# Kernel tuning notes

Hardware: AMD Instinct MI355X
Metric: run time of the kernel (lower is better)

Reference implementation:

```python
"""Hybrid diffusion / flow-matching backbone layer over latent tokens (one trunk layer).

Two parallel token mixers (multi-head latent attention with low-rank KV and a
decoupled 2-D rotary key; differential attention with a learned lambda) read the
same adaLN-modulated input through ONE combined input projection. Each branch
has a Mamba-style SiLU gate path, is projected to D_MODEL, the two branches are
merged with per-channel sigmoid gates (Griffin-style), then one output
projection. Post-LayerNorm with DeepNorm residual scaling. Context tokens form
an un-noised prefix through the same weights (modulated by c_ctx, reading only
context); latent queries attend in one softmax to all latent + all context keys.

Inputs:  x (BATCH, SEQ, D_MODEL), c (BATCH, D_MODEL), ctx (BATCH, CTX_LEN, D_MODEL),
         c_ctx (D_MODEL,), plus per-layer weights stacked along a leading DEPTH axis.
Output:  latent stream (BATCH, SEQ, D_MODEL).
"""
import math
import jax, jax.numpy as jnp
from jax import lax
import numpy as np

D_MODEL = 1024
BATCH = 8
SEQ = 8192
DEPTH = 1

CTX_LEN = 256
GRID_W = 64
ROPE_THETA = 10000.0
Q_BLOCK = 128
LN_EPS = 1e-5
RMS_EPS = 1e-6
SUBLN_EPS = 1e-5

MLA_HEADS = 8
MLA_NOPE = 64
MLA_ROPE = 32
MLA_V = 64
MLA_Q_LORA = 384
MLA_KV_LORA = 256
MLA_WIDTH = MLA_HEADS * MLA_V
MLA_SCALE = (MLA_NOPE + MLA_ROPE) ** -0.5

DIFF_HEADS = 4
DIFF_HD = 64
DIFF_WIDTH = DIFF_HEADS * 2 * DIFF_HD
DIFF_SCALE = DIFF_HD ** -0.5

IN_SPLITS = (
    MLA_Q_LORA,
    MLA_KV_LORA,
    MLA_ROPE,
    MLA_WIDTH,
    DIFF_WIDTH,
    DIFF_WIDTH,
    DIFF_WIDTH,
    DIFF_WIDTH,
    2 * D_MODEL,
)
N_IN = sum(IN_SPLITS)
IN_OFFSETS = tuple(int(o) for o in np.cumsum(IN_SPLITS)[:-1])

ALPHA = (2 * DEPTH) ** 0.25
BETA = (8 * DEPTH) ** -0.25


def _rms_norm(x, w, eps):
    x32 = x.astype(jnp.float32)
    y = x32 * lax.rsqrt(jnp.mean(x32 * x32, axis=-1, keepdims=True) + eps)
    return y.astype(x.dtype) * w


def _layer_norm(x, g, b):
    x32 = x.astype(jnp.float32)
    mu = jnp.mean(x32, axis=-1, keepdims=True)
    var = jnp.mean(jnp.square(x32 - mu), axis=-1, keepdims=True)
    return ((x32 - mu) * lax.rsqrt(var + LN_EPS)).astype(x.dtype) * g + b


def _rope_1d(x, pos):
    half = x.shape[-1] // 2
    inv = ROPE_THETA ** (-jnp.arange(half, dtype=jnp.float32) / half)
    ang = pos[:, None] * inv[None, :]
    cos = jnp.cos(ang).astype(x.dtype)
    sin = jnp.sin(ang).astype(x.dtype)
    x1, x2 = x[..., :half], x[..., half:]
    return jnp.concatenate([x1 * cos - x2 * sin, x1 * sin + x2 * cos], axis=-1)


def _rope_2d(x, row, col):
    half = x.shape[-1] // 2
    return jnp.concatenate([_rope_1d(x[..., :half], row), _rope_1d(x[..., half:], col)], axis=-1)


def _blockwise(fn, qs):
    b, h, s, _ = qs[0].shape
    blocks = tuple(q.reshape(b, h, s // Q_BLOCK, Q_BLOCK, q.shape[-1]).transpose(2, 0, 1, 3, 4) for q in qs)
    out = lax.map(lambda qb: fn(*qb), blocks)
    n = out.shape[0]
    return out.transpose(1, 2, 0, 3, 4).reshape(b, h, n * Q_BLOCK, out.shape[-1])


def _softmax_attend(q, k, v, scale):
    s = jnp.einsum('bhqd,bhkd->bhqk', q, k).astype(jnp.float32) * scale
    p = jax.nn.softmax(s, axis=-1).astype(v.dtype)
    return jnp.einsum('bhqk,bhkd->bhqd', p, v)


def _diff_attend(q1, q2, k1, k2, v, lam, scale):
    s1 = jnp.einsum('bhqd,bhkd->bhqk', q1, k1).astype(jnp.float32) * scale
    s2 = jnp.einsum('bhqd,bhkd->bhqk', q2, k2).astype(jnp.float32) * scale
    p = jax.nn.softmax(s1, axis=-1) - lam * jax.nn.softmax(s2, axis=-1)
    return jnp.einsum('bhqk,bhkd->bhqd', p.astype(v.dtype), v)


def _branch_inputs(p, q_norm, kv_norm, w_uq, w_ukv, row, col):
    """Per-group transforms on the combined projection p (B, S, N_IN).
    row/col None -> context tokens (no position)."""
    c_q, c_kv, k_r, gate_a, dq, dk, dv, gate_d, merge = jnp.split(p, IN_OFFSETS, axis=-1)
    b, s, _ = p.shape
    q = jnp.einsum('bsr,rhd->bhsd', _rms_norm(c_q, q_norm, RMS_EPS),
                   w_uq.reshape(MLA_Q_LORA, MLA_HEADS, MLA_NOPE + MLA_ROPE))
    kv = jnp.einsum('bsr,rhd->bhsd', _rms_norm(c_kv, kv_norm, RMS_EPS),
                    w_ukv.reshape(MLA_KV_LORA, MLA_HEADS, MLA_NOPE + MLA_V))
    q_nope, q_rope = q[..., :MLA_NOPE], q[..., MLA_NOPE:]
    k_nope, v_mla = kv[..., :MLA_NOPE], kv[..., MLA_NOPE:]
    k_r = k_r[:, None]
    dq = dq.reshape(b, s, DIFF_HEADS, 2, DIFF_HD).transpose(0, 2, 3, 1, 4)
    dk = dk.reshape(b, s, DIFF_HEADS, 2, DIFF_HD).transpose(0, 2, 3, 1, 4)
    dv = dv.reshape(b, s, DIFF_HEADS, 2 * DIFF_HD).transpose(0, 2, 1, 3)
    if row is not None:
        q_rope = _rope_2d(q_rope, row, col)
        k_r = _rope_2d(k_r, row, col)
        dq = _rope_2d(dq, row, col)
        dk = _rope_2d(dk, row, col)
    q_mla = jnp.concatenate([q_nope, q_rope], axis=-1)
    k_mla = jnp.concatenate([k_nope, jnp.broadcast_to(k_r, k_nope.shape[:-1] + (MLA_ROPE,))], axis=-1)
    return (q_mla, k_mla, v_mla, dq, dk, dv), (gate_a, gate_d, merge)


def _mix(q_mla, k_mla, v_mla, dq, dk, dv, gates, lam, lam_init, diff_subln, w_oa, w_ob, w_out):
    gate_a, gate_d, merge = gates
    b, s = gate_a.shape[0], gate_a.shape[1]
    o_a = _blockwise(lambda q: _softmax_attend(q, k_mla, v_mla, MLA_SCALE), (q_mla,))
    k1, k2 = dk[:, :, 0], dk[:, :, 1]
    o_d = _blockwise(lambda q1, q2: _diff_attend(q1, q2, k1, k2, dv, lam, DIFF_SCALE),
                     (dq[:, :, 0], dq[:, :, 1]))
    o_d = _rms_norm(o_d, diff_subln, SUBLN_EPS) * (1.0 - lam_init)
    o_a = o_a.transpose(0, 2, 1, 3).reshape(b, s, MLA_WIDTH)
    o_d = o_d.transpose(0, 2, 1, 3).reshape(b, s, DIFF_WIDTH)
    y_a = (o_a * jax.nn.silu(gate_a)) @ w_oa
    y_d = (o_d * jax.nn.silu(gate_d)) @ w_ob
    m_a, m_d = merge[..., :D_MODEL], merge[..., D_MODEL:]
    return (jax.nn.sigmoid(m_a) * y_a + jax.nn.sigmoid(m_d) * y_d) @ w_out


def setup_inputs(seed: int = 0) -> dict:
    key = jax.random.key(seed)
    ks = jax.random.split(key, 20)
    nrm = lambda k, shape, s: jax.random.normal(k, shape, jnp.float32) * s
    L, D = DEPTH, D_MODEL
    return {
        "x": nrm(ks[0], (BATCH, SEQ, D), 1.0),
        "c": nrm(ks[1], (BATCH, D), 1.0),
        "ctx": nrm(ks[2], (BATCH, CTX_LEN, D), 1.0),
        "c_ctx": nrm(ks[3], (D,), 1.0),
        "w_mod": nrm(ks[4], (L, D, 3 * D), 0.5 * D ** -0.5),
        "b_mod": nrm(ks[5], (L, 3 * D), 0.01),
        "w_in": nrm(ks[6], (L, D, N_IN), D ** -0.5),
        "mla_q_norm": 1.0 + nrm(ks[7], (L, MLA_Q_LORA), 0.01),
        "mla_kv_norm": 1.0 + nrm(ks[8], (L, MLA_KV_LORA), 0.01),
        "w_uq": nrm(ks[9], (L, MLA_Q_LORA, MLA_HEADS * (MLA_NOPE + MLA_ROPE)), MLA_Q_LORA ** -0.5),
        "w_ukv": nrm(ks[10], (L, MLA_KV_LORA, MLA_HEADS * (MLA_NOPE + MLA_V)), MLA_KV_LORA ** -0.5),
        "diff_lambda": nrm(ks[11], (L, 4, DIFF_HD), 0.1),
        "diff_subln": 1.0 + nrm(ks[12], (L, 2 * DIFF_HD), 0.01),
        "w_oa": nrm(ks[13], (L, MLA_WIDTH, D), BETA * MLA_WIDTH ** -0.5),
        "w_ob": nrm(ks[14], (L, DIFF_WIDTH, D), BETA * DIFF_WIDTH ** -0.5),
        "w_out": nrm(ks[15], (L, D, D), BETA * D ** -0.5),
        "ln_g": 1.0 + nrm(ks[16], (L, D), 0.01),
        "ln_b": nrm(ks[17], (L, D), 0.01),
    }


def reference(x, c, ctx, c_ctx, w_mod, b_mod, w_in, mla_q_norm, mla_kv_norm, w_uq, w_ukv,
              diff_lambda, diff_subln, w_oa, w_ob, w_out, ln_g, ln_b):
    n = x.shape[1]
    ROWS = n // GRID_W
    row = jnp.broadcast_to(jnp.arange(ROWS, dtype=jnp.float32)[:, None], (ROWS, GRID_W)).reshape(-1)
    col = jnp.broadcast_to(jnp.arange(GRID_W, dtype=jnp.float32)[None, :], (ROWS, GRID_W)).reshape(-1)
    for l in range(DEPTH):
        shift, scale, gate = jnp.split(jax.nn.silu(c) @ w_mod[l] + b_mod[l], 3, axis=-1)
        shift_c, scale_c, gate_c = jnp.split(jax.nn.silu(c_ctx) @ w_mod[l] + b_mod[l], 3, axis=-1)
        h = x * (1.0 + scale[:, None]) + shift[:, None]
        h_c = ctx * (1.0 + scale_c) + shift_c
        lat_t, lat_g = _branch_inputs(h @ w_in[l], mla_q_norm[l], mla_kv_norm[l], w_uq[l], w_ukv[l], row, col)
        ctx_t, ctx_g = _branch_inputs(h_c @ w_in[l], mla_q_norm[l], mla_kv_norm[l], w_uq[l], w_ukv[l], None, None)
        lam_init = 0.8 - 0.6 * math.exp(-0.3 * l)
        lq1, lk1, lq2, lk2 = diff_lambda[l, 0], diff_lambda[l, 1], diff_lambda[l, 2], diff_lambda[l, 3]
        lam = (jnp.exp(jnp.sum(lq1 * lk1).astype(jnp.float32))
               - jnp.exp(jnp.sum(lq2 * lk2).astype(jnp.float32)) + lam_init)
        q_mla, k_mla, v_mla, dq, dk, dv = lat_t
        q_mla_c, k_mla_c, v_mla_c, dq_c, dk_c, dv_c = ctx_t
        k_all = jnp.concatenate([k_mla_c, k_mla], axis=2)
        v_all = jnp.concatenate([v_mla_c, v_mla], axis=2)
        dk_all = jnp.concatenate([dk_c, dk], axis=3)
        dv_all = jnp.concatenate([dv_c, dv], axis=2)
        y = _mix(q_mla, k_all, v_all, dq, dk_all, dv_all, lat_g, lam, lam_init,
                 diff_subln[l], w_oa[l], w_ob[l], w_out[l])
        if l + 1 < DEPTH:
            y_c = _mix(q_mla_c, k_mla_c, v_mla_c, dq_c, dk_c, dv_c, ctx_g, lam, lam_init,
                       diff_subln[l], w_oa[l], w_ob[l], w_out[l])
            ctx = _layer_norm(ALPHA * ctx + gate_c * y_c, ln_g[l], ln_b[l])
        x = _layer_norm(ALPHA * x + gate[:, None] * y, ln_g[l], ln_b[l])
    return x
```

## Files before the change

### kernel.hip

```cpp
#include <hip/hip_runtime.h>
#include <hip/hip_cooperative_groups.h>
#include <cstdio>
#include <cstdint>
namespace cg = cooperative_groups;
__device__ __forceinline__ int opq(int v) { asm volatile("" : "+v"(v)); return v; }
__device__ __forceinline__ int lane_id_v() { int l; asm volatile("v_mbcnt_lo_u32_b32 %0, -1, 0\n\tv_mbcnt_hi_u32_b32 %0, -1, %0" : "=v"(l)); return l; }
namespace pg8 {
#define PG8_LAS __attribute__((address_space(3)))
typedef unsigned short bf16_t;
typedef short bf16x8 __attribute__((ext_vector_type(8)));
typedef float f32x4 __attribute__((ext_vector_type(4)));
typedef unsigned u32x4 __attribute__((ext_vector_type(4)));
constexpr int BM = 256, BK = 64, HALF = 128, HTB = HALF * BK * 2  , STAGE_BYTES = 8 * HTB, NXCD = 8, WGM = 8;

__host__ __device__ __forceinline__ int lds_byte(int r, int c) { const int st = (r >> 4) * 2 + (c >> 5), rr = r & 15, cc = c & 31, ob = rr * 64 + cc * 2; return st * 1024 + (ob ^ (((ob >> 9) & 1) << 5)); }
__host__ __device__ __forceinline__ void stage_rc(int b, int& R, int& C) { const int st = b / 1024, sb = b % 1024, swz = sb ^ (((sb >> 9) & 1) << 5); R = (st >> 1) * 16 + swz / 64; C = (st & 1) * 32 + (swz % 64) / 2; }
__host__ __device__ __forceinline__ int perm32(int rho) { const int n = rho >> 4, i = rho & 15; return 8 * (i >> 2) + 4 * n + (i & 3); }

struct Unit { int pm, pn; };
struct Gemm { const bf16_t* A; const bf16_t* Bt; int M, N, K; };

struct StaticOrder {
    int nM, nN, nwg, G, c;
    __host__ __device__ void init(int M, int N, int G_, int c_) { nM = M / BM; nN = N / BM; nwg = nM * nN; G = G_; c = c_; }
    __host__ __device__ bool next(int i, Unit& u) const {
        const long L = (long)i * G + c; if (L >= nwg) return false;
        int wgid = (int)L; { const int q = nwg / NXCD, r = nwg % NXCD, xcd = wgid % NXCD, off = wgid / NXCD; wgid = (xcd < r ? xcd * (q + 1) : r * (q + 1) + (xcd - r) * q) + off; }
        const int nig = WGM * nN, gid = wgid / nig, fm = gid * WGM, gsz = (nM - fm) < WGM ? (nM - fm) : WGM;
        u.pm = fm + ((wgid % nig) % gsz); u.pn = (wgid % nig) / gsz; return true;
    }
    __device__ __forceinline__ void a_ready(const Unit&) const {}
    __device__ __forceinline__ void done(const Unit&) const {}
};

template <class Epi, class Sched, bool ALIGN_EPI = false, bool SP2 = false>
__device__ __forceinline__ void gemm_phase(PG8_LAS unsigned char* lds, const Gemm g, const Sched& S, const Epi& E, const int wid  ) {
    const int lane = lane_id_v(), tid = wid * 64 + lane, wr = wid >> 2, wc = wid & 3, fr = lane & 15, fq = lane >> 4;
    const int K = g.K, nt = K / BK;
    unsigned voffA[2], voffB[2];
// ... 101 lines not shown
    if constexpr (Epi::AFTER_DRAIN) { E.fused(acc, cur, wr, wc, fr, fq, lds, wid, lane); S.done(cur); }
#undef PG8_SA
#undef PG8_SB
#undef PG8_STAGE
#undef PG8_LDA
#undef PG8_LDB
#undef PG8_MMA
#undef PG8_WAIT_V
#undef PG8_WAIT_L
#undef PG8_BAR
#undef PG8_SCHED
}
}
constexpr int DM = 1024, NB = 8, SEQ = 8192, CTX = 256, SKV = SEQ + CTX;
constexpr int MLAT = NB * SEQ, MALL = MLAT + NB * CTX;
constexpr int NINP = 5376;
typedef unsigned short bf16_t;
typedef short bf16x8 __attribute__((ext_vector_type(8)));
typedef short s16x4 __attribute__((ext_vector_type(4)));
typedef float f32x16 __attribute__((ext_vector_type(16)));
typedef float f32x4 __attribute__((ext_vector_type(4)));
typedef unsigned u32x4 __attribute__((ext_vector_type(4)));
typedef unsigned u32x2 __attribute__((ext_vector_type(2)));
#define LAS __attribute__((address_space(3)))
#define SBAR() __builtin_amdgcn_sched_barrier(0)
__device__ __forceinline__ unsigned cvtpk(float lo, float hi) { unsigned r; asm volatile("v_cvt_pk_bf16_f32 %0, %1, %2" : "=v"(r) : "v"(lo), "v"(hi)); return r; }
__device__ __forceinline__ unsigned f2bf(float f) { unsigned u = __builtin_bit_cast(unsigned, f); return (u + 0x7fffu + ((u >> 16) & 1u)) >> 16; }
__device__ __forceinline__ float bf2f(unsigned short b) { return __builtin_bit_cast(float, (unsigned)b << 16); }
__device__ __forceinline__ float bflo(unsigned w) { return __builtin_bit_cast(float, w << 16); }
__device__ __forceinline__ float bfhi(unsigned w) { return __builtin_bit_cast(float, w & 0xffff0000u); }
__device__ __forceinline__ float sigmoidf_(float v) { return 1.f / (1.f + __expf(-v)); }
__device__ __forceinline__ float wave_sum(float v) {
#pragma unroll
    for (int o = 1; o < 64; o <<= 1) v += __shfl_xor(v, o);
    return v;
}

namespace att {
template <bool MLA> struct Cfg {
    static constexpr int DQK = MLA ? 96 : 64, DV = MLA ? 64 : 128, NQ = DQK / 16, NCB = DV / 32;
    static constexpr int KROWB = MLA ? 256 : 128;
    static constexpr int LDQ = MLA ? 768 : 512, LDK = MLA ? 768 : 512, LDV = 512;
    static constexpr int SHM_V = 64 * DV * 2, SHM_K = 64 * KROWB;
};
constexpr float THR = 8.f;
__device__ __forceinline__ int crow(int r, int hi) { return (r & 3) + 8 * (r >> 2) + 4 * hi; }
template <bool MLA> __device__ __forceinline__ int kswz(int row, int colB) {
    if constexpr (MLA) return row * 256 + (colB ^ ((row & 15) << 4));
    else return row * 128 + (colB ^ (((row >> 1) & 7) << 4));
}
__device__ __forceinline__ void partialSM(f32x16& p0, f32x16& p1, float& m_reg, float& mn, float& alpha, const float C, const float THRS) {
    float pmax = p0[0];
#pragma unroll
    for (int r = 1; r < 16; ++r) pmax = fmaxf(pmax, p0[r]);
#pragma unroll
    for (int r = 0; r < 16; ++r) pmax = fmaxf(pmax, p1[r]);
    { auto rr = __builtin_amdgcn_permlane32_swap(__float_as_uint(pmax), __float_as_uint(pmax), false, false);
      pmax = fmaxf(__uint_as_float(rr[0]), __uint_as_float(rr[1])); }
    if (__builtin_expect(__all(pmax - m_reg <= THRS), 1)) { mn = m_reg; alpha = 1.f; }
    else { mn = fmaxf(m_reg, pmax); alpha = __builtin_amdgcn_exp2f((m_reg - mn) * C); m_reg = mn; }
    float mnC = -mn * C;
#pragma unroll
    for (int r = 0; r < 16; ++r) p0[r] = fmaf(p0[r], C, mnC);
#pragma unroll
    for (int r = 0; r < 16; ++r) p1[r] = fmaf(p1[r], C, mnC);
#pragma unroll
    for (int r = 0; r < 16; ++r) p0[r] = __builtin_amdgcn_exp2f(p0[r]);
}
__device__ __forceinline__ void finishSM(f32x16& p0, f32x16& p1, float alpha, float& l_reg, bf16x8& pa0, bf16x8& pa1, bf16x8& pa2, bf16x8& pa3) {
#pragma unroll
    for (int r = 0; r < 16; ++r) p1[r] = __builtin_amdgcn_exp2f(p1[r]);
    float ps = 0;
#pragma unroll
    for (int r = 0; r < 16; ++r) ps += p0[r];
#pragma unroll
    for (int r = 0; r < 16; ++r) ps += p1[r];
    { auto rr = __builtin_amdgcn_permlane32_swap(__float_as_uint(ps), __float_as_uint(ps), false, false);
      ps = __uint_as_float(rr[0]) + __uint_as_float(rr[1]); }
    l_reg = l_reg * alpha + ps;
#define PK4(P, BASE, OUT) do { unsigned a0 = cvtpk(P[BASE + 0], P[BASE + 1]), a1 = cvtpk(P[BASE + 2], P[BASE + 3]);   \
    unsigned b0 = cvtpk(P[BASE + 4], P[BASE + 5]), b1 = cvtpk(P[BASE + 6], P[BASE + 7]);                              \
    auto r0 = __builtin_amdgcn_permlane32_swap(a0, b0, false, false); auto r1 = __builtin_amdgcn_permlane32_swap(a1, b1, false, false); \
    u32x4 w = {r0[0], r1[0], r0[1], r1[1]}; OUT = *reinterpret_cast<bf16x8*>(&w); } while (0)
    PK4(p0, 0, pa0); PK4(p0, 8, pa1); PK4(p1, 0, pa2); PK4(p1, 8, pa3);
#undef PK4
}
template <bool MLA> __device__ __forceinline__ void qkt(f32x16& p0, f32x16& p1, const char* Ks, const bf16x8* qr, int r32, int hi) {
    p0 = f32x16{}; p1 = f32x16{};
#pragma unroll
    for (int d0 = 0; d0 < Cfg<MLA>::NQ; ++d0) { int cb = (d0 * 16 + hi * 8) * 2;
        bf16x8 b0 = *reinterpret_cast<const bf16x8*>(Ks + kswz<MLA>(r32, cb));
        bf16x8 b1 = *reinterpret_cast<const bf16x8*>(Ks + kswz<MLA>(32 + r32, cb));
        p0 = __builtin_amdgcn_mfma_f32_32x32x16_bf16(b0, qr[d0], p0, 0, 0, 0);
        p1 = __builtin_amdgcn_mfma_f32_32x32x16_bf16(b1, qr[d0], p1, 0, 0, 0); }
}
template <int NCB> __device__ __forceinline__ int v_st(int k, int c) { const int kk = (k & ~0xC) | ((k & 4) << 1) | ((k & 8) >> 1); return ((kk >> 3) * NCB + (c >> 5)) * 512 + ((kk & 7) * 32 + (c & 31)) * 2; }
__device__ __forceinline__ int v_rd_base(int lane) { return ((lane & 3) << 3) | (((lane >> 2) & 3) << 6) | (((lane >> 4) & 1) << 5) | (((lane >> 5) & 1) << 8); }
template <int NCB> constexpr int v_rd_off(int d0, int ks, int half) { return d0 * 512 + (ks * 2 + half) * NCB * 512; }
template <int OFF> __device__ __forceinline__ s16x4 tr_read(int vb) {
    s16x4 r; asm volatile("ds_read_b64_tr_b16 %0, %1 offset:%2" : "=&v"(r) : "v"(vb), "i"(OFF) : "memory"); return r;
}
template <int NCB, int D0> __device__ __forceinline__ void pv_one(f32x16& od, int vb, bf16x8 pa0, bf16x8 pa1, bf16x8 pa2, bf16x8 pa3) {
    const s16x4 l0 = tr_read<v_rd_off<NCB>(D0, 0, 0)>(vb), h0 = tr_read<v_rd_off<NCB>(D0, 0, 1)>(vb), l1 = tr_read<v_rd_off<NCB>(D0, 1, 0)>(vb), h1 = tr_read<v_rd_off<NCB>(D0, 1, 1)>(vb);
    const s16x4 l2 = tr_read<v_rd_off<NCB>(D0, 2, 0)>(vb), h2 = tr_read<v_rd_off<NCB>(D0, 2, 1)>(vb), l3 = tr_read<v_rd_off<NCB>(D0, 3, 0)>(vb), h3 = tr_read<v_rd_off<NCB>(D0, 3, 1)>(vb);
    asm volatile("s_waitcnt lgkmcnt(0)" ::: "memory"); SBAR();
#define PK(L, H) (bf16x8){L[0], L[1], L[2], L[3], H[0], H[1], H[2], H[3]}
    od = __builtin_amdgcn_mfma_f32_32x32x16_bf16(pa0, PK(l0, h0), od, 0, 0, 0);
    od = __builtin_amdgcn_mfma_f32_32x32x16_bf16(pa1, PK(l1, h1), od, 0, 0, 0);
    od = __builtin_amdgcn_mfma_f32_32x32x16_bf16(pa2, PK(l2, h2), od, 0, 0, 0);
    od = __builtin_amdgcn_mfma_f32_32x32x16_bf16(pa3, PK(l3, h3), od, 0, 0, 0);
#undef PK
}
template <int NCB> __device__ __forceinline__ void pv_all(f32x16* o, int vb, bf16x8 pa0, bf16x8 pa1, bf16x8 pa2, bf16x8 pa3) {
    pv_one<NCB, 0>(o[0], vb, pa0, pa1, pa2, pa3); pv_one<NCB, 1>(o[1], vb, pa0, pa1, pa2, pa3);
    if constexpr (NCB == 4) { pv_one<NCB, 2>(o[2], vb, pa0, pa1, pa2, pa3); pv_one<NCB, 3>(o[3], vb, pa0, pa1, pa2, pa3); }
}

template <bool MLA>
__device__ __forceinline__ void attn_core(const bf16_t* __restrict__ Qb, const bf16_t* __restrict__ Kh, const bf16_t* __restrict__ Vh, int seq, char* lds,
                                          f32x16 (&o)[Cfg<MLA>::NCB], const int wid  ) {
    using CF = Cfg<MLA>;
    constexpr int NQ = CF::NQ, NCB = CF::NCB, SHM_V = CF::SHM_V, SHM_K = CF::SHM_K, LDQ = CF::LDQ, LDK = CF::LDK, LDV = CF::LDV;
    constexpr float SCALE = MLA ? 0.10206207261596575f : 0.125f;
    constexpr float C = SCALE * 1.4426950408889634f, THRS = THR / SCALE;
    const int lane = lane_id_v(), tid = wid * 64 + lane, r32 = lane & 31, hi = lane >> 5;
    char* V_lds = lds; char* K_lds = lds + 2 * SHM_V;
    float* wsp = (float*)(lds + 2 * SHM_V + 2 * SHM_K) + wid * 64; float* li_l = wsp; float* al_l = wsp + 32;
    float m_reg = -1e30f, l_reg = 0; bf16x8 qr[NQ];
#pragma unroll
    for (int d = 0; d < NCB; ++d) o[d] = f32x16{};
    const bf16_t* Qw = Qb + (long)(wid * 32 + r32) * LDQ + hi * 8;
#pragma unroll
    for (int d0 = 0; d0 < NQ; ++d0) qr[d0] = *reinterpret_cast<const bf16x8*>(Qw + d0 * 16);
    const int vr0 = MLA ? (tid >> 3) : (tid >> 4), vc0 = MLA ? (tid & 7) * 8 : (tid & 15) * 8;
    const int vst0 = v_st<NCB>(vr0, vc0), vst1 = v_st<NCB>(32 + vr0, vc0);
    const int kcA = MLA ? tid : tid, krA = MLA ? (kcA / 12) : (tid >> 3), kcolA = MLA ? (kcA % 12) * 8 : (tid & 7) * 8;
    const int kcB = 512 + (tid & 255), krB = kcB / 12, kcolB = (kcB % 12) * 8;
    const int kstA = kswz<MLA>(krA, kcolA * 2), kstB = kswz<MLA>(krB, kcolB * 2);
    const int vb0 = (int)(uintptr_t)V_lds + v_rd_base(lane);
    struct { bf16x8 a, b, c; } sr_[2];
#define SLOAD(i, k0) do { if constexpr (MLA) { \
        sr_[i].a = *reinterpret_cast<const bf16x8*>(&Vh[(long)((k0) + vr0) * LDV + vc0]); \
        sr_[i].b = *reinterpret_cast<const bf16x8*>(&Kh[(long)((k0) + krA) * LDK + kcolA]); \
        sr_[i].c = *reinterpret_cast<const bf16x8*>(&Kh[(long)((k0) + krB) * LDK + kcolB]); \
    } else { \
        sr_[i].a = *reinterpret_cast<const bf16x8*>(&Vh[(long)((k0) + vr0) * LDV + vc0]); \
        sr_[i].b = *reinterpret_cast<const bf16x8*>(&Vh[(long)((k0) + 32 + vr0) * LDV + vc0]); \
        sr_[i].c = *reinterpret_cast<const bf16x8*>(&Kh[(long)((k0) + krA) * LDK + kcolA]); } } while (0)
#define SWRITE(bf, i) do { if constexpr (MLA) { \
        *(bf16x8*)(V_lds + (bf) * SHM_V + vst0) = sr_[i].a; \
        *(bf16x8*)(K_lds + (bf) * SHM_K + kstA) = sr_[i].b; \
        if (tid < 256) *(bf16x8*)(K_lds + (bf) * SHM_K + kstB) = sr_[i].c; \
    } else { \
        *(bf16x8*)(V_lds + (bf) * SHM_V + vst0) = sr_[i].a; \
        *(bf16x8*)(V_lds + (bf) * SHM_V + vst1) = sr_[i].b; \
        *(bf16x8*)(K_lds + (bf) * SHM_K + kstA) = sr_[i].c; } } while (0)
#define SWAIT() asm volatile("s_waitcnt vmcnt(3)" ::: "memory")
#define RESC(a) do { if (__any((a) < 1.f)) { if (hi == 0) al_l[r32] = (a); asm volatile("s_waitcnt lgkmcnt(0)" ::: "memory"); \
    _Pragma("unroll") for (int d = 0; d < NCB; ++d) _Pragma("unroll") for (int r = 0; r < 16; ++r) o[d][r] *= al_l[crow(r, hi)]; } } while (0)
    f32x16 pA0, pA1, pB0, pB1; float mnA, mnB, alA, alB; bf16x8 pa0, pa1, pa2, pa3; const int NT = seq / 64;
    constexpr int SE = 0, SO = 1;
    SLOAD(SE, 0); asm volatile("s_waitcnt vmcnt(0)" ::: "memory"); SWRITE(0, SE); __syncthreads();
    qkt<MLA>(pA0, pA1, K_lds, qr, r32, hi); partialSM(pA0, pA1, m_reg, mnA, alA, C, THRS);
    SLOAD(SO, 64); if (2 < NT) SLOAD(SE, 2 * 64);
    SWAIT(); SWRITE(1, SO); __syncthreads();
    for (int j = 1; j + 1 < NT; j += 2) {
        SBAR(); qkt<MLA>(pB0, pB1, K_lds + SHM_K, qr, r32, hi);
        finishSM(pA0, pA1, alA, l_reg, pa0, pa1, pa2, pa3); SBAR();
        SLOAD(SO, (j + 2) * 64); SBAR();
        pv_all<NCB>(o, vb0, pa0, pa1, pa2, pa3); partialSM(pB0, pB1, m_reg, mnB, alB, C, THRS);
        __syncthreads(); SWAIT(); SWRITE(0, SE);
        RESC(alB); __syncthreads();
        SBAR(); qkt<MLA>(pA0, pA1, K_lds, qr, r32, hi);
        finishSM(pB0, pB1, alB, l_reg, pa0, pa1, pa2, pa3); SBAR();
        if (j + 3 < NT) SLOAD(SE, (j + 3) * 64); SBAR();
        pv_all<NCB>(o, vb0 + SHM_V, pa0, pa1, pa2, pa3); partialSM(pA0, pA1, m_reg, mnA, alA, C, THRS);
        __syncthreads(); SWAIT(); SWRITE(1, SO);
        RESC(alA); __syncthreads();
    }
    SBAR(); qkt<MLA>(pB0, pB1, K_lds + SHM_K, qr, r32, hi);
    finishSM(pA0, pA1, alA, l_reg, pa0, pa1, pa2, pa3); SBAR();
    pv_all<NCB>(o, vb0, pa0, pa1, pa2, pa3); partialSM(pB0, pB1, m_reg, mnB, alB, C, THRS);
    __syncthreads(); RESC(alB);
    finishSM(pB0, pB1, alB, l_reg, pa0, pa1, pa2, pa3); SBAR();
    pv_all<NCB>(o, vb0 + SHM_V, pa0, pa1, pa2, pa3);
    if (hi == 0) li_l[r32] = l_reg; asm volatile("s_waitcnt lgkmcnt(0)" ::: "memory");
#pragma unroll
    for (int r = 0; r < 16; ++r) { const float rl = __builtin_amdgcn_rcpf(li_l[crow(r, hi)]);
#pragma unroll
        for (int d = 0; d < NCB; ++d) o[d][r] *= rl; }
#undef SLOAD
#undef SWRITE
#undef SWAIT
#undef RESC
}
}
typedef float2 cs_t;
__device__ __forceinline__ void store8(bf16_t* p, f32x4 v0, f32x4 v1) {
    u32x4 w; w.x = cvtpk(v0[0], v0[1]); w.y = cvtpk(v0[2], v0[3]); w.z = cvtpk(v1[0], v1[1]); w.w = cvtpk(v1[2], v1[3]);
    *(u32x4*)p = w;
}
__device__ __forceinline__ float dot8(f32x4 v0, f32x4 v1) { return (v0[0] * v0[0] + v0[1] * v0[1]) + (v0[2] * v0[2] + v0[3] * v0[3]) + (v1[0] * v1[0] + v1[1] * v1[1]) + (v1[2] * v1[2] + v1[3] * v1[3]); }
__device__ __forceinline__ void rope64(f32x4& v0, f32x4& v1, const cs_t* __restrict__ CS16, int gr, int gc, int wc, int fq, bool apply) {
    f32x4 p0, p1;
#pragma unroll
    for (int j = 0; j < 4; ++j) { p0[j] = __shfl_xor(v0[j], 32); p1[j] = __shfl_xor(v1[j], 32); }
    if (apply) {
        const int pos = (wc & 1) ? gc : gr; const cs_t* t = CS16 + pos * 16 + 8 * (fq & 1);
        const float sg = (fq < 2) ? -1.f : 1.f;
#pragma unroll
        for (int j = 0; j < 4; ++j) { const cs_t a = t[j], b = t[4 + j];
            v0[j] = v0[j] * a.x + sg * p0[j] * a.y; v1[j] = v1[j] * b.x + sg * p1[j] * b.y; }
    }
}
__device__ __forceinline__ void rope32(f32x4& v0, f32x4& v1, const cs_t* __restrict__ CS8, int gr, int gc, int g, bool apply) {
    f32x4 p0, p1;
#pragma unroll
    for (int j = 0; j < 4; ++j) { p0[j] = __shfl_xor(v0[j], 16); p1[j] = __shfl_xor(v1[j], 16); }
    if (apply) {
        const int pos = (g >= 2) ? gc : gr; const cs_t* t = CS8 + pos * 8;
        const float sg = (g & 1) ? 1.f : -1.f;
#pragma unroll
        for (int j = 0; j < 4; ++j) { const cs_t a = t[j], b = t[4 + j];
            v0[j] = v0[j] * a.x + sg * p0[j] * a.y; v1[j] = v1[j] * b.x + sg * p1[j] * b.y; }
    }
}
#define EPI_ARGS const pg8::f32x4 (&acc)[2][2][4][2], const pg8::Unit& u, int wr, int wc, int fr, int fq
#define EPI_RECOMPUTE { const int l_ = lane_id_v(); fr = l_ & 15; fq = l_ >> 4; }

struct EpiP1 {
    static constexpr bool PERM = true, AFTER_DRAIN = false;
    bf16_t *CKV, *CQ, *KMLA, *GA, *DQ, *DK, *DV, *GD, *MG; float *SSKV, *SSQ; const cs_t *CS16, *CS8;
    __device__ __forceinline__ void operator()(EPI_ARGS) const {
        EPI_RECOMPUTE
        const int pm = u.pm, pn = u.pn; const bool lat = pm < 256;
        if (!lat && !(pn == 0 || pn == 2 || (pn >= 7 && pn <= 10))) return;
        const int row0 = pm * 256 + wr * 64 + fr;
        const int kv0 = (lat ? (pm >> 5) * SKV + CTX + (pm & 31) * 256 : (pm - 256) * SKV) + wr * 64 + fr;
        const int lcw = wc * 32 + 8 * fq;
#pragma unroll
        for (int ai = 0; ai < 2; ++ai)
#pragma unroll
            for (int m = 0; m < 4; ++m) {
                __builtin_amdgcn_sched_barrier(0); const int row = opq(row0 + ai * 128 + m * 16), kvrow = kv0 + (row - row0);
                const int s = row & (SEQ - 1), gr = s >> 6, gc = s & 63;
                float ssq = 0.f;
#pragma unroll
                for (int bj = 0; bj < 2; ++bj) {
                    f32x4 v0 = acc[ai][bj][m][0], v1 = acc[ai][bj][m][1]; const int lc = bj * 128 + lcw;
                    if (pn == 0) { ssq += dot8(v0, v1); store8(CKV + (size_t)kvrow * 256 + lc, v0, v1); }
                    else if (pn == 1) { ssq += dot8(v0, v1); store8(CQ + (size_t)row * 384 + lc, v0, v1); }
                    else if (pn == 2) {
                        if (bj == 0) { if (lat) { ssq += dot8(v0, v1); store8(CQ + (size_t)row * 384 + 256 + lc, v0, v1); } }
                        else if (wc == 0) { rope32(v0, v1, CS8, gr, gc, fq, lat);
#pragma unroll
                            for (int h = 0; h < 8; ++h) store8(KMLA + (size_t)kvrow * 768 + h * 96 + 64 + 8 * fq, v0, v1); }
                    }
                    else if (pn <= 4 || pn == 11 || pn == 12) {
#pragma unroll
                        for (int j = 0; j < 4; ++j) { v0[j] = v0[j] * sigmoidf_(v0[j]); v1[j] = v1[j] * sigmoidf_(v1[j]); }
                        bf16_t* dst = (pn <= 4) ? GA + (size_t)row * 512 + (pn - 3) * 256 + lc : GD + (size_t)row * 512 + (pn - 11) * 256 + lc;
                        store8(dst, v0, v1);
                    }
                    else if (pn <= 6) { rope64(v0, v1, CS16, gr, gc, wc, fq, true); store8(DQ + (size_t)row * 512 + (pn - 5) * 256 + lc, v0, v1); }
                    else if (pn <= 8) { rope64(v0, v1, CS16, gr, gc, wc, fq, lat); store8(DK + (size_t)kvrow * 512 + (pn - 7) * 256 + lc, v0, v1); }
                    else if (pn <= 10) { store8(DV + (size_t)kvrow * 512 + (pn - 9) * 256 + lc, v0, v1); }
                    else {
#pragma unroll
                        for (int j = 0; j < 4; ++j) { v0[j] = sigmoidf_(v0[j]); v1[j] = sigmoidf_(v1[j]); }
                        store8(MG + (size_t)row * 2048 + (pn - 13) * 256 + lc, v0, v1);
                    }
                }
                if (pn <= 2) {
                    ssq += __shfl_xor(ssq, 16); ssq += __shfl_xor(ssq, 32);
                    if (fq == 0) { if (pn == 0) atomicAdd(SSKV + kvrow, ssq); else if (lat) atomicAdd(SSQ + row, ssq); }
                }
            }
    }
};
struct EpiQ {
    static constexpr bool PERM = true, AFTER_DRAIN = false;
    bf16_t* QMLA; const float* SSQ; const cs_t* CS8;
    __device__ __forceinline__ void operator()(EPI_ARGS) const {
        EPI_RECOMPUTE
        const int row0 = u.pm * 256 + wr * 64 + fr;
#pragma unroll
        for (int ai = 0; ai < 2; ++ai)
#pragma unroll
            for (int m = 0; m < 4; ++m) {
                __builtin_amdgcn_sched_barrier(0); const int row = opq(row0 + ai * 128 + m * 16); const int s = row & (SEQ - 1), gr = s >> 6, gc = s & 63;
                const float rs = 1.f / sqrtf(SSQ[row] * (1.f / 384.f) + 1e-6f);
#pragma unroll
                for (int bj = 0; bj < 2; ++bj) {
                    f32x4 v0 = acc[ai][bj][m][0] * rs, v1 = acc[ai][bj][m][1] * rs;
                    const int c0 = u.pn * 256 + bj * 128 + wc * 32 + 8 * fq, d = c0 % 96;
                    rope32(v0, v1, CS8, gr, gc, (d - 64) >> 3, d >= 64);
                    store8(QMLA + (size_t)row * 768 + c0, v0, v1);
                }
            }
    }
};
struct EpiKV {
    static constexpr bool PERM = true, AFTER_DRAIN = false;
    bf16_t *KMLA, *VMLA; const float* SSKV;
    __device__ __forceinline__ void operator()(EPI_ARGS) const {
        EPI_RECOMPUTE
        const int row0 = u.pm * 256 + wr * 64 + fr;
#pragma unroll
        for (int ai = 0; ai < 2; ++ai)
#pragma unroll
            for (int m = 0; m < 4; ++m) {
                __builtin_amdgcn_sched_barrier(0); const int row = opq(row0 + ai * 128 + m * 16);
                const float rs = 1.f / sqrtf(SSKV[row] * (1.f / 256.f) + 1e-6f);
#pragma unroll
                for (int bj = 0; bj < 2; ++bj) {
                    const f32x4 v0 = acc[ai][bj][m][0] * rs, v1 = acc[ai][bj][m][1] * rs;
                    const int h = u.pn * 2 + bj, d = wc * 32 + 8 * fq;
                    if (wc < 2) store8(KMLA + (size_t)row * 768 + h * 96 + d, v0, v1);
                    else store8(VMLA + (size_t)row * 512 + h * 64 + (d - 64), v0, v1);
                }
            }
    }
};
template <bool ACCUM> struct EpiZ {
// ... 149 lines not shown
    grid.sync();

    if (PHMASK & (1 << 1)) for (int m = gw; m < MALL; m += NGW) {
        LANE_TID
        const float* src; const float* mod;
        if (m < MLAT) { src = a.x + (size_t)m * 1024; mod = MOD + (size_t)(m >> 13) * 3072; } else { src = a.ctx + (size_t)(m - MLAT) * 1024; mod = MOD + 8 * 3072; }
#pragma unroll
        for (int j = 0; j < 4; ++j) { const int c4 = lane + 64 * j;
            const f32x4 v = ((const f32x4*)src)[c4], sh = ((const f32x4*)mod)[c4], sc = ((const f32x4*)(mod + 1024))[c4];
            const f32x4 h = v * (sc + 1.f) + sh; u32x2 w; w.x = cvtpk(h[0], h[1]); w.y = cvtpk(h[2], h[3]);
            *(u32x2*)(HBF + (size_t)m * 1024 + c4 * 4) = w; }
    }
    grid.sync();

    if (PHMASK & (1 << 2)) {
        pg8::Gemm g{HBF, WIN, MALL, NINP, 1024}; pg8::StaticOrder S; S.init(MALL, NINP, G, bid);
        EpiP1 E{CKV, CQ, KMLA, GA, DQ, DK, DV, GD, MG, SSKV, SSQ, CS16, CS8};
        pg8::gemm_phase<EpiP1, pg8::StaticOrder, true, true>(ldsp, g, S, E, wave);
    }
    grid.sync();

    if (PHMASK & (1 << 3)) {
        pg8::Gemm g{CQ, WUQ, MLAT, 768, 384}; pg8::StaticOrder S; S.init(MLAT, 768, G, bid);
        EpiQ E{QMLA, SSQ, CS8};
        pg8::gemm_phase<EpiQ, pg8::StaticOrder, true, true>(ldsp, g, S, E, wave);
    }
    if (PHMASK & (1 << 4)) {
        pg8::Gemm g{CKV, WUKV, MALL, 1024, 256}; pg8::StaticOrder S; S.init(MALL, 1024, G, bid);
        EpiKV E{KMLA, VMLA, SSKV};
        pg8::gemm_phase<EpiKV, pg8::StaticOrder, true, true>(ldsp, g, S, E, wave);
    }
    grid.sync();

    if (PHMASK & (1 << 5)) {
        float lam;
        { LANE_TID
        { const float s1 = wave_sum(a.dlam[lane] * a.dlam[64 + lane]), s2 = wave_sum(a.dlam[128 + lane] * a.dlam[192 + lane]); lam = __expf(s1) - __expf(s2) + 0.2f; } }
        const bool xcd_order = (G == 256);
        const int nrounds = xcd_order ? 12 : (NB * 12 * 32 + G - 1) / G;
        for (int rd = 0; rd < nrounds; ++rd) {
            int b, hs, qb;
            if (xcd_order) { b = bid & 7; qb = bid >> 3; hs = rd; }
            else { const int idx = rd * G + bid; if (idx >= NB * 12 * 32) break; b = idx / (12 * 32); hs = (idx / 32) % 12; qb = idx % 32; }
            const size_t qrow0 = (size_t)b * SEQ + qb * 256, krow0 = (size_t)b * SKV;
            __syncthreads();
            LANE_TID
            const int r32 = lane & 31, hi = lane >> 5;
            if (hs < 8) { if (PHMASK & (1 << 5)) {
                f32x16 o[2];
                att::attn_core<true>(QMLA + qrow0 * 768 + hs * 96, KMLA + krow0 * 768 + hs * 96, VMLA + krow0 * 512 + hs * 64, SKV, (char*)lds, o, wave);
                char* T = (char*)lds + 51200 + wave * 8192; char* tw = T + hi * 512 + r32 * 2;
#pragma unroll
                for (int r = 0; r < 16; ++r)
#pragma unroll
                    for (int d0 = 0; d0 < 2; ++d0) *(bf16_t*)(tw + ((r & 3) + 8 * (r >> 2)) * 128 + d0 * 64) = (bf16_t)cvtpk(o[d0][r], o[d0][r]);
#pragma unroll
                for (int j = 0; j < 4; ++j) { const int id = j * 64 + lane, row = id >> 3, c8 = id & 7;
                    const u32x4 t = *(const u32x4*)(T + id * 16);
                    bf16_t* gp = GA + (qrow0 + wave * 32 + row) * 512 + hs * 64 + c8 * 8; const u32x4 g = *(const u32x4*)gp;
                    u32x4 w; w.x = cvtpk(bflo(t.x) * bflo(g.x), bfhi(t.x) * bfhi(g.x)); w.y = cvtpk(bflo(t.y) * bflo(g.y), bfhi(t.y) * bfhi(g.y));
                    w.z = cvtpk(bflo(t.z) * bflo(g.z), bfhi(t.z) * bfhi(g.z)); w.w = cvtpk(bflo(t.w) * bflo(g.w), bfhi(t.w) * bfhi(g.w));
                    *(u32x4*)gp = w; }
            } } else if (PHMASK & (1 << 6)) {
                const int h = hs - 8;
                unsigned* stash = (unsigned*)(lds + 51200 + wave * 8192) + lane;
                f32x16 o[4];
                att::attn_core<false>(DQ + qrow0 * 512 + h * 128, DK + krow0 * 512 + h * 128, DV + krow0 * 512 + h * 128, SKV, (char*)lds, o, wave);
#pragma unroll
                for (int d0 = 0; d0 < 4; ++d0)
#pragma unroll
                    for (int r = 0; r < 16; r += 2) stash[(d0 * 8 + (r >> 1)) * 64] = cvtpk(o[d0][r], o[d0][r + 1]);
                att::attn_core<false>(DQ + qrow0 * 512 + h * 128 + 64, DK + krow0 * 512 + h * 128 + 64, DV + krow0 * 512 + h * 128, SKV, (char*)lds, o, wave);
#pragma unroll
                for (int d0 = 0; d0 < 4; ++d0)
#pragma unroll
                    for (int r = 0; r < 16; r += 2) { const unsigned w = stash[(d0 * 8 + (r >> 1)) * 64];
                        o[d0][r] = bflo(w) - lam * o[d0][r]; o[d0][r + 1] = bfhi(w) - lam * o[d0][r + 1]; }
                asm volatile("s_waitcnt lgkmcnt(0)" ::: "memory"); SBAR();
                char* T = (char*)lds + 51200 + wave * 8192; char* tw = T + hi * 1024 + r32 * 2;
#pragma unroll
                for (int r = 0; r < 16; ++r)
#pragma unroll
                    for (int d0 = 0; d0 < 4; ++d0) *(bf16_t*)(tw + ((r & 3) + 8 * (r >> 2)) * 256 + d0 * 64) = (bf16_t)cvtpk(o[d0][r], o[d0][r]);
                const int c16 = lane & 15;
                const f32x4 sw0 = *(const f32x4*)(a.subln + c16 * 8), sw1 = *(const f32x4*)(a.subln + c16 * 8 + 4);
#pragma unroll
                for (int j = 0; j < 8; ++j) { const int id = j * 64 + lane, row = id >> 4;
                    const u32x4 t = *(const u32x4*)(T + id * 16);
                    float e[8] = {bflo(t.x), bfhi(t.x), bflo(t.y), bfhi(t.y), bflo(t.z), bfhi(t.z), bflo(t.w), bfhi(t.w)};
                    float ss = 0.f;
#pragma unroll
                    for (int k = 0; k < 8; ++k) ss += e[k] * e[k];
                    ss += __shfl_xor(ss, 1); ss += __shfl_xor(ss, 2); ss += __shfl_xor(ss, 4); ss += __shfl_xor(ss, 8);
                    const float rs = 0.8f / sqrtf(ss * (1.f / 128.f) + 1e-5f);
                    bf16_t* gp = GD + (qrow0 + wave * 32 + row) * 512 + h * 128 + c16 * 8; const u32x4 g = *(const u32x4*)gp;
                    u32x4 w; w.x = cvtpk(e[0] * rs * sw0[0] * bflo(g.x), e[1] * rs * sw0[1] * bfhi(g.x)); w.y = cvtpk(e[2] * rs * sw0[2] * bflo(g.y), e[3] * rs * sw0[3] * bfhi(g.y));
                    w.z = cvtpk(e[4] * rs * sw1[0] * bflo(g.z), e[5] * rs * sw1[1] * bfhi(g.z)); w.w = cvtpk(e[6] * rs * sw1[2] * bflo(g.w), e[7] * rs * sw1[3] * bfhi(g.w));
                    *(u32x4*)gp = w; }
            }
        }
    }
    grid.sync();

    if (PHMASK & (1 << 7)) {
        pg8::Gemm g{GA, WOA, MLAT, 1024, 512}; pg8::StaticOrder S; S.init(MLAT, 1024, G, bid);
        EpiZ<false> E{Z, MG};
        pg8::gemm_phase<EpiZ<false>, pg8::StaticOrder, true, true>(ldsp, g, S, E, wave);
    }
    if (PHMASK & (1 << 8)) {
        pg8::Gemm g{GD, WOB, MLAT, 1024, 512}; pg8::StaticOrder S; S.init(MLAT, 1024, G, bid);
        EpiZ<true> E{Z, MG + 1024};
        pg8::gemm_phase<EpiZ<true>, pg8::StaticOrder, true, true>(ldsp, g, S, E, wave);
    }
    grid.sync();

    if (PHMASK & (1 << 9)) {
        pg8::Gemm g{Z, WOUT, MLAT, 1024, 1024}; pg8::StaticOrder S; S.init(MLAT, 1024, G, bid);
        EpiOut E{a.out, a.x, MOD};
        pg8::gemm_phase<EpiOut, pg8::StaticOrder, true, true>(ldsp, g, S, E, wave);
    }
    grid.sync();

    if (PHMASK & (1 << 10)) for (int m = gw; m < MLAT; m += NGW) {
        LANE_TID
        f32x4* rowp = (f32x4*)(a.out + (size_t)m * 1024) + lane;
        f32x4 v[4]; float s = 0.f;
// ... 35 lines not shown
```

Baseline: 5.927 ms.

## Fold softmax scale into Q projections and fuse max subtraction into QK accumulator

Folds the attention scale and log2(e) into the Q-side epilogues, so QK^T scores come out already in the exp2 domain. The accumulator is seeded with the negated running max, which removes the per-element FMA rescale. The row-sum is now computed with an extra MFMA against a ones vector instead of VALU adds plus a permlane reduction. Shuffles are replaced with explicit ds_bpermute, and lambda is made wave-uniform via readfirstlane. Trade-offs: the row sums now come from bf16-rounded probabilities, and the reference max can drift within the threshold, both of which shift numerics slightly.

```diff
diff --git a/kernel.hip b/kernel.hip
--- a/kernel.hip
+++ b/kernel.hip
@@ -5,6 +5,8 @@
 namespace cg = cooperative_groups;
 __device__ __forceinline__ int opq(int v) { asm volatile("" : "+v"(v)); return v; }
 __device__ __forceinline__ int lane_id_v() { int l; asm volatile("v_mbcnt_lo_u32_b32 %0, -1, 0\n\tv_mbcnt_hi_u32_b32 %0, -1, %0" : "=v"(l)); return l; }
+__device__ __forceinline__ float shflx(float v, int mask) { return __builtin_bit_cast(float, __builtin_amdgcn_ds_bpermute((lane_id_v() ^ mask) << 2, __builtin_bit_cast(int, v))); }
+__device__ __forceinline__ float shfli(float v, int idx4) { return __builtin_bit_cast(float, __builtin_amdgcn_ds_bpermute(idx4, __builtin_bit_cast(int, v))); }
 namespace pg8 {
 #define PG8_LAS __attribute__((address_space(3)))
 typedef unsigned short bf16_t;
@@ -172,7 +174,7 @@
 __device__ __forceinline__ float sigmoidf_(float v) { return 1.f / (1.f + __expf(-v)); }
 __device__ __forceinline__ float wave_sum(float v) {
 #pragma unroll
-    for (int o = 1; o < 64; o <<= 1) v += __shfl_xor(v, o);
+    for (int o = 1; o < 64; o <<= 1) v += shflx(v, o);
     return v;
 }
 
@@ -189,35 +191,35 @@
     if constexpr (MLA) return row * 256 + (colB ^ ((row & 15) << 4));
     else return row * 128 + (colB ^ (((row >> 1) & 7) << 4));
 }
-__device__ __forceinline__ void partialSM(f32x16& p0, f32x16& p1, float& m_reg, float& mn, float& alpha, const float C, const float THRS) {
-    float pmax = p0[0];
-#pragma unroll
-    for (int r = 1; r < 16; ++r) pmax = fmaxf(pmax, p0[r]);
-#pragma unroll
-    for (int r = 0; r < 16; ++r) pmax = fmaxf(pmax, p1[r]);
+__device__ __forceinline__ float max3f(float a, float b, float c) { float r; asm("v_max3_f32 %0, %1, %2, %3" : "=v"(r) : "v"(a), "v"(b), "v"(c)); return r; }
+template <bool FIRST> __device__ __forceinline__ void partialSM(f32x16& p0, f32x16& p1, float& m2, f32x16& negm, float& alpha) {
+    constexpr float THR2 = THR * 1.4426950408889634f;
+    float pmax = max3f(p0[0], p0[1], p0[2]);
+#pragma unroll
+    for (int r = 3; r < 15; r += 2) pmax = max3f(pmax, p0[r], p0[r + 1]);
+    pmax = max3f(pmax, p0[15], p1[0]);
+#pragma unroll
+    for (int r = 1; r < 15; r += 2) pmax = max3f(pmax, p1[r], p1[r + 1]);
+    pmax = fmaxf(pmax, p1[15]);
     { auto rr = __builtin_amdgcn_permlane32_swap(__float_as_uint(pmax), __float_as_uint(pmax), false, false);
       pmax = fmaxf(__uint_as_float(rr[0]), __uint_as_float(rr[1])); }
-    if (__builtin_expect(__all(pmax - m_reg <= THRS), 1)) { mn = m_reg; alpha = 1.f; }
-    else { mn = fmaxf(m_reg, pmax); alpha = __builtin_amdgcn_exp2f((m_reg - mn) * C); m_reg = mn; }
-    float mnC = -mn * C;
-#pragma unroll
-    for (int r = 0; r < 16; ++r) p0[r] = fmaf(p0[r], C, mnC);
-#pragma unroll
-    for (int r = 0; r < 16; ++r) p1[r] = fmaf(p1[r], C, mnC);
+    if (!FIRST && __builtin_expect(__all(pmax <= THR2), 1)) { alpha = 1.f; }
+    else {
+        const float delta = FIRST ? pmax : fmaxf(pmax, 0.f);
+        alpha = FIRST ? 1.f : __builtin_amdgcn_exp2f(-delta);
+        m2 += delta;
+#pragma unroll
+        for (int r = 0; r < 16; ++r) { p0[r] -= delta; p1[r] -= delta; }
+        const float nm = -m2;
+#pragma unroll
+        for (int r = 0; r < 16; ++r) negm[r] = nm;
+    }
 #pragma unroll
     for (int r = 0; r < 16; ++r) p0[r] = __builtin_amdgcn_exp2f(p0[r]);
 }
-__device__ __forceinline__ void finishSM(f32x16& p0, f32x16& p1, float alpha, float& l_reg, bf16x8& pa0, bf16x8& pa1, bf16x8& pa2, bf16x8& pa3) {
+__device__ __forceinline__ void finishSM(f32x16& p0, f32x16& p1, bf16x8& pa0, bf16x8& pa1, bf16x8& pa2, bf16x8& pa3) {
 #pragma unroll
     for (int r = 0; r < 16; ++r) p1[r] = __builtin_amdgcn_exp2f(p1[r]);
-    float ps = 0;
-#pragma unroll
-    for (int r = 0; r < 16; ++r) ps += p0[r];
-#pragma unroll
-    for (int r = 0; r < 16; ++r) ps += p1[r];
-    { auto rr = __builtin_amdgcn_permlane32_swap(__float_as_uint(ps), __float_as_uint(ps), false, false);
-      ps = __uint_as_float(rr[0]) + __uint_as_float(rr[1]); }
-    l_reg = l_reg * alpha + ps;
 #define PK4(P, BASE, OUT) do { unsigned a0 = cvtpk(P[BASE + 0], P[BASE + 1]), a1 = cvtpk(P[BASE + 2], P[BASE + 3]);   \
     unsigned b0 = cvtpk(P[BASE + 4], P[BASE + 5]), b1 = cvtpk(P[BASE + 6], P[BASE + 7]);                              \
     auto r0 = __builtin_amdgcn_permlane32_swap(a0, b0, false, false); auto r1 = __builtin_amdgcn_permlane32_swap(a1, b1, false, false); \
@@ -225,8 +227,8 @@
     PK4(p0, 0, pa0); PK4(p0, 8, pa1); PK4(p1, 0, pa2); PK4(p1, 8, pa3);
 #undef PK4
 }
-template <bool MLA> __device__ __forceinline__ void qkt(f32x16& p0, f32x16& p1, const char* Ks, const bf16x8* qr, int r32, int hi) {
-    p0 = f32x16{}; p1 = f32x16{};
+template <bool MLA> __device__ __forceinline__ void qkt(f32x16& p0, f32x16& p1, const char* Ks, const bf16x8* qr, const f32x16& negm, int r32, int hi) {
+    p0 = negm; p1 = negm;
 #pragma unroll
     for (int d0 = 0; d0 < Cfg<MLA>::NQ; ++d0) { int cb = (d0 * 16 + hi * 8) * 2;
         bf16x8 b0 = *reinterpret_cast<const bf16x8*>(Ks + kswz<MLA>(r32, cb));
@@ -251,7 +253,10 @@
     od = __builtin_amdgcn_mfma_f32_32x32x16_bf16(pa3, PK(l3, h3), od, 0, 0, 0);
 #undef PK
 }
-template <int NCB> __device__ __forceinline__ void pv_all(f32x16* o, int vb, bf16x8 pa0, bf16x8 pa1, bf16x8 pa2, bf16x8 pa3) {
+template <int NCB> __device__ __forceinline__ void pv_all(f32x16* o, f32x16& ol, int vb, bf16x8 pa0, bf16x8 pa1, bf16x8 pa2, bf16x8 pa3) {
+    { const short one = (short)0x3F80; const bf16x8 ones = {one, one, one, one, one, one, one, one};
+      ol = __builtin_amdgcn_mfma_f32_32x32x16_bf16(pa0, ones, ol, 0, 0, 0); ol = __builtin_amdgcn_mfma_f32_32x32x16_bf16(pa1, ones, ol, 0, 0, 0);
+      ol = __builtin_amdgcn_mfma_f32_32x32x16_bf16(pa2, ones, ol, 0, 0, 0); ol = __builtin_amdgcn_mfma_f32_32x32x16_bf16(pa3, ones, ol, 0, 0, 0); }
     pv_one<NCB, 0>(o[0], vb, pa0, pa1, pa2, pa3); pv_one<NCB, 1>(o[1], vb, pa0, pa1, pa2, pa3);
     if constexpr (NCB == 4) { pv_one<NCB, 2>(o[2], vb, pa0, pa1, pa2, pa3); pv_one<NCB, 3>(o[3], vb, pa0, pa1, pa2, pa3); }
 }
@@ -261,12 +266,10 @@
                                           f32x16 (&o)[Cfg<MLA>::NCB], const int wid  ) {
     using CF = Cfg<MLA>;
     constexpr int NQ = CF::NQ, NCB = CF::NCB, SHM_V = CF::SHM_V, SHM_K = CF::SHM_K, LDQ = CF::LDQ, LDK = CF::LDK, LDV = CF::LDV;
-    constexpr float SCALE = MLA ? 0.10206207261596575f : 0.125f;
-    constexpr float C = SCALE * 1.4426950408889634f, THRS = THR / SCALE;
     const int lane = lane_id_v(), tid = wid * 64 + lane, r32 = lane & 31, hi = lane >> 5;
     char* V_lds = lds; char* K_lds = lds + 2 * SHM_V;
-    float* wsp = (float*)(lds + 2 * SHM_V + 2 * SHM_K) + wid * 64; float* li_l = wsp; float* al_l = wsp + 32;
-    float m_reg = -1e30f, l_reg = 0; bf16x8 qr[NQ];
+    float* wsp = (float*)(lds + 2 * SHM_V + 2 * SHM_K) + wid * 64; float* al_l = wsp + 32;
+    float m2 = 0.f; f32x16 negm = f32x16{}, ol = f32x16{}; bf16x8 qr[NQ];
 #pragma unroll
     for (int d = 0; d < NCB; ++d) o[d] = f32x16{};
     const bf16_t* Qw = Qb + (long)(wid * 32 + r32) * LDQ + hi * 8;
@@ -297,36 +300,35 @@
         *(bf16x8*)(K_lds + (bf) * SHM_K + kstA) = sr_[i].c; } } while (0)
 #define SWAIT() asm volatile("s_waitcnt vmcnt(3)" ::: "memory")
 #define RESC(a) do { if (__any((a) < 1.f)) { if (hi == 0) al_l[r32] = (a); asm volatile("s_waitcnt lgkmcnt(0)" ::: "memory"); \
-    _Pragma("unroll") for (int d = 0; d < NCB; ++d) _Pragma("unroll") for (int r = 0; r < 16; ++r) o[d][r] *= al_l[crow(r, hi)]; } } while (0)
-    f32x16 pA0, pA1, pB0, pB1; float mnA, mnB, alA, alB; bf16x8 pa0, pa1, pa2, pa3; const int NT = seq / 64;
+    _Pragma("unroll") for (int r = 0; r < 16; ++r) { const float al_ = al_l[crow(r, hi)]; ol[r] *= al_; _Pragma("unroll") for (int d = 0; d < NCB; ++d) o[d][r] *= al_; } } } while (0)
+    f32x16 pA0, pA1, pB0, pB1; float alA, alB; bf16x8 pa0, pa1, pa2, pa3; const int NT = seq / 64;
     constexpr int SE = 0, SO = 1;
     SLOAD(SE, 0); asm volatile("s_waitcnt vmcnt(0)" ::: "memory"); SWRITE(0, SE); __syncthreads();
-    qkt<MLA>(pA0, pA1, K_lds, qr, r32, hi); partialSM(pA0, pA1, m_reg, mnA, alA, C, THRS);
+    qkt<MLA>(pA0, pA1, K_lds, qr, negm, r32, hi); partialSM<true>(pA0, pA1, m2, negm, alA);
     SLOAD(SO, 64); if (2 < NT) SLOAD(SE, 2 * 64);
     SWAIT(); SWRITE(1, SO); __syncthreads();
     for (int j = 1; j + 1 < NT; j += 2) {
-        SBAR(); qkt<MLA>(pB0, pB1, K_lds + SHM_K, qr, r32, hi);
-        finishSM(pA0, pA1, alA, l_reg, pa0, pa1, pa2, pa3); SBAR();
+        SBAR(); qkt<MLA>(pB0, pB1, K_lds + SHM_K, qr, negm, r32, hi);
+        finishSM(pA0, pA1, pa0, pa1, pa2, pa3); SBAR();
         SLOAD(SO, (j + 2) * 64); SBAR();
-        pv_all<NCB>(o, vb0, pa0, pa1, pa2, pa3); partialSM(pB0, pB1, m_reg, mnB, alB, C, THRS);
+        pv_all<NCB>(o, ol, vb0, pa0, pa1, pa2, pa3); partialSM<false>(pB0, pB1, m2, negm, alB);
         __syncthreads(); SWAIT(); SWRITE(0, SE);
         RESC(alB); __syncthreads();
-        SBAR(); qkt<MLA>(pA0, pA1, K_lds, qr, r32, hi);
-        finishSM(pB0, pB1, alB, l_reg, pa0, pa1, pa2, pa3); SBAR();
+        SBAR(); qkt<MLA>(pA0, pA1, K_lds, qr, negm, r32, hi);
+        finishSM(pB0, pB1, pa0, pa1, pa2, pa3); SBAR();
         if (j + 3 < NT) SLOAD(SE, (j + 3) * 64); SBAR();
-        pv_all<NCB>(o, vb0 + SHM_V, pa0, pa1, pa2, pa3); partialSM(pA0, pA1, m_reg, mnA, alA, C, THRS);
+        pv_all<NCB>(o, ol, vb0 + SHM_V, pa0, pa1, pa2, pa3); partialSM<false>(pA0, pA1, m2, negm, alA);
         __syncthreads(); SWAIT(); SWRITE(1, SO);
         RESC(alA); __syncthreads();
     }
-    SBAR(); qkt<MLA>(pB0, pB1, K_lds + SHM_K, qr, r32, hi);
-    finishSM(pA0, pA1, alA, l_reg, pa0, pa1, pa2, pa3); SBAR();
-    pv_all<NCB>(o, vb0, pa0, pa1, pa2, pa3); partialSM(pB0, pB1, m_reg, mnB, alB, C, THRS);
+    SBAR(); qkt<MLA>(pB0, pB1, K_lds + SHM_K, qr, negm, r32, hi);
+    finishSM(pA0, pA1, pa0, pa1, pa2, pa3); SBAR();
+    pv_all<NCB>(o, ol, vb0, pa0, pa1, pa2, pa3); partialSM<false>(pB0, pB1, m2, negm, alB);
     __syncthreads(); RESC(alB);
-    finishSM(pB0, pB1, alB, l_reg, pa0, pa1, pa2, pa3); SBAR();
-    pv_all<NCB>(o, vb0 + SHM_V, pa0, pa1, pa2, pa3);
-    if (hi == 0) li_l[r32] = l_reg; asm volatile("s_waitcnt lgkmcnt(0)" ::: "memory");
-#pragma unroll
-    for (int r = 0; r < 16; ++r) { const float rl = __builtin_amdgcn_rcpf(li_l[crow(r, hi)]);
+    finishSM(pB0, pB1, pa0, pa1, pa2, pa3); SBAR();
+    pv_all<NCB>(o, ol, vb0 + SHM_V, pa0, pa1, pa2, pa3);
+#pragma unroll
+    for (int r = 0; r < 16; ++r) { const float rl = __builtin_amdgcn_rcpf(ol[r]);
 #pragma unroll
         for (int d = 0; d < NCB; ++d) o[d][r] *= rl; }
 #undef SLOAD
@@ -342,9 +344,9 @@
 }
 __device__ __forceinline__ float dot8(f32x4 v0, f32x4 v1) { return (v0[0] * v0[0] + v0[1] * v0[1]) + (v0[2] * v0[2] + v0[3] * v0[3]) + (v1[0] * v1[0] + v1[1] * v1[1]) + (v1[2] * v1[2] + v1[3] * v1[3]); }
 __device__ __forceinline__ void rope64(f32x4& v0, f32x4& v1, const cs_t* __restrict__ CS16, int gr, int gc, int wc, int fq, bool apply) {
-    f32x4 p0, p1;
-#pragma unroll
-    for (int j = 0; j < 4; ++j) { p0[j] = __shfl_xor(v0[j], 32); p1[j] = __shfl_xor(v1[j], 32); }
+    f32x4 p0, p1; const int ix = (lane_id_v() ^ 32) << 2;
+#pragma unroll
+    for (int j = 0; j < 4; ++j) { p0[j] = shfli(v0[j], ix); p1[j] = shfli(v1[j], ix); }
     if (apply) {
         const int pos = (wc & 1) ? gc : gr; const cs_t* t = CS16 + pos * 16 + 8 * (fq & 1);
         const float sg = (fq < 2) ? -1.f : 1.f;
@@ -354,9 +356,9 @@
     }
 }
 __device__ __forceinline__ void rope32(f32x4& v0, f32x4& v1, const cs_t* __restrict__ CS8, int gr, int gc, int g, bool apply) {
-    f32x4 p0, p1;
-#pragma unroll
-    for (int j = 0; j < 4; ++j) { p0[j] = __shfl_xor(v0[j], 16); p1[j] = __shfl_xor(v1[j], 16); }
+    f32x4 p0, p1; const int ix = (lane_id_v() ^ 16) << 2;
+#pragma unroll
+    for (int j = 0; j < 4; ++j) { p0[j] = shfli(v0[j], ix); p1[j] = shfli(v1[j], ix); }
     if (apply) {
         const int pos = (g >= 2) ? gc : gr; const cs_t* t = CS8 + pos * 8;
         const float sg = (g & 1) ? 1.f : -1.f;
@@ -402,7 +404,8 @@
                         bf16_t* dst = (pn <= 4) ? GA + (size_t)row * 512 + (pn - 3) * 256 + lc : GD + (size_t)row * 512 + (pn - 11) * 256 + lc;
                         store8(dst, v0, v1);
                     }
-                    else if (pn <= 6) { rope64(v0, v1, CS16, gr, gc, wc, fq, true); store8(DQ + (size_t)row * 512 + (pn - 5) * 256 + lc, v0, v1); }
+                    else if (pn <= 6) { v0 = v0 * 0.18033688011112042f; v1 = v1 * 0.18033688011112042f;
+                        rope64(v0, v1, CS16, gr, gc, wc, fq, true); store8(DQ + (size_t)row * 512 + (pn - 5) * 256 + lc, v0, v1); }
                     else if (pn <= 8) { rope64(v0, v1, CS16, gr, gc, wc, fq, lat); store8(DK + (size_t)kvrow * 512 + (pn - 7) * 256 + lc, v0, v1); }
                     else if (pn <= 10) { store8(DV + (size_t)kvrow * 512 + (pn - 9) * 256 + lc, v0, v1); }
                     else {
@@ -412,7 +415,7 @@
                     }
                 }
                 if (pn <= 2) {
-                    ssq += __shfl_xor(ssq, 16); ssq += __shfl_xor(ssq, 32);
+                    ssq += shflx(ssq, 16); ssq += shflx(ssq, 32);
                     if (fq == 0) { if (pn == 0) atomicAdd(SSKV + kvrow, ssq); else if (lat) atomicAdd(SSQ + row, ssq); }
                 }
             }
@@ -429,7 +432,7 @@
 #pragma unroll
             for (int m = 0; m < 4; ++m) {
                 __builtin_amdgcn_sched_barrier(0); const int row = opq(row0 + ai * 128 + m * 16); const int s = row & (SEQ - 1), gr = s >> 6, gc = s & 63;
-                const float rs = 1.f / sqrtf(SSQ[row] * (1.f / 384.f) + 1e-6f);
+                const float rs = 0.14724445f / sqrtf(SSQ[row] * (1.f / 384.f) + 1e-6f);
 #pragma unroll
                 for (int bj = 0; bj < 2; ++bj) {
                     f32x4 v0 = acc[ai][bj][m][0] * rs, v1 = acc[ai][bj][m][1] * rs;
@@ -645,10 +648,10 @@
     }
     grid.sync();
 
-    if (PHMASK & (1 << 5)) {
+    if (PHMASK & (3 << 5)) {
         float lam;
         { LANE_TID
-        { const float s1 = wave_sum(a.dlam[lane] * a.dlam[64 + lane]), s2 = wave_sum(a.dlam[128 + lane] * a.dlam[192 + lane]); lam = __expf(s1) - __expf(s2) + 0.2f; } }
+        { const float s1 = wave_sum(a.dlam[lane] * a.dlam[64 + lane]), s2 = wave_sum(a.dlam[128 + lane] * a.dlam[192 + lane]); lam = __builtin_bit_cast(float, __builtin_amdgcn_readfirstlane(__builtin_bit_cast(int, __expf(s1) - __expf(s2) + 0.2f))); } }
         const bool xcd_order = (G == 256);
         const int nrounds = xcd_order ? 12 : (NB * 12 * 32 + G - 1) / G;
         for (int rd = 0; rd < nrounds; ++rd) {
@@ -704,7 +707,7 @@
                     float ss = 0.f;
 #pragma unroll
                     for (int k = 0; k < 8; ++k) ss += e[k] * e[k];
-                    ss += __shfl_xor(ss, 1); ss += __shfl_xor(ss, 2); ss += __shfl_xor(ss, 4); ss += __shfl_xor(ss, 8);
+                    ss += shflx(ss, 1); ss += shflx(ss, 2); ss += shflx(ss, 4); ss += shflx(ss, 8);
                     const float rs = 0.8f / sqrtf(ss * (1.f / 128.f) + 1e-5f);
                     bf16_t* gp = GD + (qrow0 + wave * 32 + row) * 512 + h * 128 + c16 * 8; const u32x4 g = *(const u32x4*)gp;
                     u32x4 w; w.x = cvtpk(e[0] * rs * sw0[0] * bflo(g.x), e[1] * rs * sw0[1] * bfhi(g.x)); w.y = cvtpk(e[2] * rs * sw0[2] * bflo(g.y), e[3] * rs * sw0[3] * bfhi(g.y));
```

Result: faster. 5.731 ms (-3.3%).
